# Kernel optimization log

Measured on AMD Instinct MI355X. Metric: run time of the kernel, lower is better.

## Reference

```python
import math
import jax, jax.numpy as jnp
from jax import lax

D_MODEL = 1024
BATCH = 4
SEQ = 8192
DEPTH = 4

GRID_W = 64
CTX_LEN = 256
N_MIXERS = 3
N_POOL_LAYERS = len(range(0, DEPTH, N_MIXERS))
N_DIFF_LAYERS = len(range(1, DEPTH, N_MIXERS))
N_NAT_LAYERS = len(range(2, DEPTH, N_MIXERS))
D_FF = ((8 * D_MODEL // 3 + 255) // 256) * 256
N_MOD = 9
POOL_WINDOWS = (2, 4, 8, 16)
POOL_GROUPS = len(POOL_WINDOWS)
POOL_GW = D_MODEL // POOL_GROUPS
DIFF_HEADS = 8
DIFF_HD = D_MODEL // DIFF_HEADS // 2
NAT_HEADS = 16
NAT_HD = D_MODEL // NAT_HEADS
NAT_WIN_ROWS = 8
NAT_WIN_COLS = 16
ROPE_THETA = 10000.0
Q_BLOCK = 128
NORM_EPS = 1e-6


def rms_norm(x, g):
    xf = x.astype(jnp.float32)
    y = xf * lax.rsqrt(jnp.mean(xf * xf, axis=-1, keepdims=True) + NORM_EPS)
    return (y * g.astype(jnp.float32)).astype(x.dtype)


def modulate(h, shift, scale):
    return h * (1 + scale) + shift


def swiglu(h, w_in, w_out):
    g, u = jnp.split(h @ w_in, 2, axis=-1)
    return (jax.nn.silu(g) * u) @ w_out


def ffn_step(s, g, shift, scale, gate, w_in, w_out):
    return s + 0.5 * gate * swiglu(modulate(rms_norm(s, g), shift, scale), w_in, w_out)


def pool_mix(h, w, scale):
    b, n, d = h.shape
    hf = h.astype(jnp.float32)
    cs = jnp.concatenate([jnp.zeros((b, 1, d), jnp.float32), jnp.cumsum(hf, axis=1)], axis=1)
    t = jnp.arange(n)
    outs = []
    for gi, win in enumerate(POOL_WINDOWS):
        lo = jnp.clip(t - win // 2, 0, n - 1)
        hi = jnp.clip(t - win // 2 + win - 1, 0, n - 1)
        sl = slice(gi * POOL_GW, (gi + 1) * POOL_GW)
        csg = cs[:, :, sl]
        mean = (csg[:, hi + 1] - csg[:, lo]) / (hi - lo + 1).astype(jnp.float32)[None, :, None]
        outs.append(mean - hf[:, :, sl])
    diff = jnp.stack(outs, axis=2).astype(h.dtype)
    y = jnp.einsum('bngc,gce->bnge', diff, w).reshape(b, n, d)
    return y * scale


def axial_angles(n):
    t = jnp.arange(n)
    rows = (t // GRID_W).astype(jnp.float32)
    cols = (t % GRID_W).astype(jnp.float32)
    per_axis = DIFF_HD // 2
    inv = ROPE_THETA ** (-jnp.arange(0, per_axis, 2, dtype=jnp.float32) / per_axis)
    return rows[:, None] * inv, cols[:, None] * inv


def rotate(x, ang):
    m = x.shape[-1] // 2
    x1, x2 = x[..., :m], x[..., m:]
    cos, sin = jnp.cos(ang), jnp.sin(ang)
    return jnp.concatenate([x1 * cos - x2 * sin, x2 * cos + x1 * sin], axis=-1)


def rope_2d(x, row_ang, col_ang):
    shape = (1, x.shape[1]) + (1,) * (x.ndim - 3) + (row_ang.shape[-1],)
    ra, ca = row_ang.reshape(shape), col_ang.reshape(shape)
    xf = x.astype(jnp.float32)
    half = x.shape[-1] // 2
    out = jnp.concatenate([rotate(xf[..., :half], ra), rotate(xf[..., half:], ca)], axis=-1)
    return out.astype(x.dtype)


def diff_attention(h_lat, h_ctx, w_qkv, lam, subln_g, w_o, lam_init, want_ctx):
    b, n, d = h_lat.shape
    scale = DIFF_HD ** -0.5

    def proj(h):
        q, k, v = jnp.split(h @ w_qkv, 3, axis=-1)
        s = h.shape[:2]
        return (q.reshape(s + (DIFF_HEADS, 2, DIFF_HD)), k.reshape(s + (DIFF_HEADS, 2, DIFF_HD)),
                v.reshape(s + (DIFF_HEADS, 2 * DIFF_HD)))

    q_l, k_l, v_l = proj(h_lat)
    q_c, k_c, v_c = proj(h_ctx)
    ra, ca = axial_angles(n)
    q_l = rope_2d(q_l, ra, ca)
    k_l = rope_2d(k_l, ra, ca)
    lf = lam.astype(jnp.float32)
    lam_full = jnp.exp(jnp.sum(lf[0] * lf[1])) - jnp.exp(jnp.sum(lf[2] * lf[3])) + lam_init

    def attend(q, k, v):
        s = jnp.einsum('bqhjd,bkhjd->bhjqk', q, k).astype(jnp.float32) * scale
        p = jax.nn.softmax(s, axis=-1)
        a = p[:, :, 0] - lam_full * p[:, :, 1]
        return jnp.einsum('bhqk,bkhe->bqhe', a.astype(v.dtype), v)

    k_all = jnp.concatenate([k_l, k_c], axis=1)
    v_all = jnp.concatenate([v_l, v_c], axis=1)
    nb = n // Q_BLOCK
    q_blocks = jnp.moveaxis(q_l.reshape(b, nb, Q_BLOCK, DIFF_HEADS, 2, DIFF_HD), 1, 0)
    o_l = lax.map(lambda qb: attend(qb, k_all, v_all), q_blocks)
    o_l = jnp.moveaxis(o_l, 0, 1).reshape(b, n, DIFF_HEADS, 2 * DIFF_HD)

    def finish(o):
        o = rms_norm(o, subln_g) * (1 - lam_init)
        return o.reshape(o.shape[:2] + (d,)) @ w_o

    out_l = finish(o_l)
    out_c = finish(attend(q_c, k_c, v_c)) if want_ctx else None
    return out_l, out_c


def neighbourhood_attention(h_lat, h_ctx, w_qkv, b_qkv, rpb, w_o, b_o, want_ctx):
    b, n, d = h_lat.shape
    n_rows = n // GRID_W
    wr = min(NAT_WIN_ROWS, n_rows)
    wc = min(NAT_WIN_COLS, GRID_W)
    scale = NAT_HD ** -0.5

    def proj(h):
        q, k, v = jnp.split(h @ w_qkv + b_qkv, 3, axis=-1)
        s = h.shape[:2] + (NAT_HEADS, NAT_HD)
        return q.reshape(s) * scale, k.reshape(s), v.reshape(s)

    q_l, k_l, v_l = proj(h_lat)
    q_c, k_c, v_c = proj(h_ctx)
    gshape = (b, n_rows, GRID_W, NAT_HEADS, NAT_HD)
    k_g = k_l.reshape(gshape)
    v_g = v_l.reshape(gshape)
    q_rows = jnp.moveaxis(q_l.reshape(gshape), 1, 0)
    qcol = jnp.arange(GRID_W)
    col_start = jnp.clip(qcol - wc // 2, 0, GRID_W - wc)
    col_idx = col_start[:, None] + jnp.arange(wc)[None, :]
    col_off = col_idx - qcol[:, None] + (NAT_WIN_COLS - 1)

    def row_block(args):
        r, q = args
        rs = jnp.clip(r - wr // 2, 0, n_rows - wr)
        k_band = lax.dynamic_slice_in_dim(k_g, rs, wr, axis=1)
        v_band = lax.dynamic_slice_in_dim(v_g, rs, wr, axis=1)
        k_win = k_band[:, :, col_idx]
        v_win = v_band[:, :, col_idx]
        row_off = rs + jnp.arange(wr) - r + (NAT_WIN_ROWS - 1)
        bias = rpb[:, row_off[:, None, None], col_off[None, :, :]]
        bias = jnp.transpose(bias, (0, 2, 1, 3)).astype(jnp.float32)
        s_win = jnp.einsum('bqhd,bwqchd->bhqwc', q, k_win).astype(jnp.float32) + bias[None]
        s_ctx = jnp.einsum('bqhd,bkhd->bhqk', q, k_c).astype(jnp.float32)
        s = jnp.concatenate([s_win.reshape(b, NAT_HEADS, GRID_W, wr * wc), s_ctx], axis=-1)
        p = jax.nn.softmax(s, axis=-1).astype(v_win.dtype)
        p_win = p[..., :wr * wc].reshape(b, NAT_HEADS, GRID_W, wr, wc)
        p_ctx = p[..., wr * wc:]
        return (jnp.einsum('bhqwc,bwqchd->bqhd', p_win, v_win)
                + jnp.einsum('bhqk,bkhd->bqhd', p_ctx, v_c))

    o = lax.map(row_block, (jnp.arange(n_rows), q_rows))
    out_l = jnp.moveaxis(o, 0, 1).reshape(b, n, d) @ w_o + b_o
    out_c = None
    if want_ctx:
        s = jnp.einsum('bqhd,bkhd->bhqk', q_c, k_c).astype(jnp.float32)
        p = jax.nn.softmax(s, axis=-1).astype(v_c.dtype)
        o_c = jnp.einsum('bhqk,bkhd->bqhd', p, v_c)
        out_c = o_c.reshape(o_c.shape[0], o_c.shape[1], d) @ w_o + b_o
    return out_l, out_c


def setup_inputs(seed: int = 0) -> dict:
    key = jax.random.key(seed)
    ks = jax.random.split(key, 24)
    D = D_MODEL

    def nrm(k, shape, std):
        return jax.random.normal(k, shape, jnp.float32) * std

    return {
        'x': nrm(ks[0], (BATCH, SEQ, D), 1.0),
        'c': nrm(ks[1], (BATCH, D), 1.0),
        'ctx': nrm(ks[2], (BATCH, CTX_LEN, D), 1.0),
        'c_ctx': nrm(ks[3], (D,), 1.0),
        'ada_w': nrm(ks[4], (DEPTH, D, N_MOD * D), 0.5 * D ** -0.5),
        'ada_b': nrm(ks[5], (DEPTH, N_MOD * D), 0.01),
        'norm_g': 1.0 + nrm(ks[6], (DEPTH, 3, D), 0.1),
        'ffn_w_in': nrm(ks[7], (DEPTH, 2, D, 2 * D_FF), D ** -0.5),
        'ffn_w_out': nrm(ks[8], (DEPTH, 2, D_FF, D), D_FF ** -0.5),
        'pool_w': nrm(ks[9], (N_POOL_LAYERS, POOL_GROUPS, POOL_GW, POOL_GW), POOL_GW ** -0.5),
        'pool_scale': 1.0 + nrm(ks[10], (N_POOL_LAYERS, D), 0.1),
        'diff_w_qkv': nrm(ks[11], (N_DIFF_LAYERS, D, 3 * D), D ** -0.5),
        'diff_lam': nrm(ks[12], (N_DIFF_LAYERS, 4, DIFF_HD), 0.1),
        'diff_subln_g': 1.0 + nrm(ks[13], (N_DIFF_LAYERS, 2 * DIFF_HD), 0.1),
        'diff_w_o': nrm(ks[14], (N_DIFF_LAYERS, D, D), D ** -0.5),
        'nat_w_qkv': nrm(ks[15], (N_NAT_LAYERS, D, 3 * D), D ** -0.5),
        'nat_b_qkv': nrm(ks[16], (N_NAT_LAYERS, 3 * D), 0.01),
        'nat_rpb': nrm(ks[17], (N_NAT_LAYERS, NAT_HEADS, 2 * NAT_WIN_ROWS - 1, 2 * NAT_WIN_COLS - 1), 0.1),
        'nat_w_o': nrm(ks[18], (N_NAT_LAYERS, D, D), D ** -0.5),
        'nat_b_o': nrm(ks[19], (N_NAT_LAYERS, D), 0.01),
        'final_g': 1.0 + nrm(ks[20], (D,), 0.1),
    }


def reference(x, c, ctx, c_ctx, ada_w, ada_b, norm_g, ffn_w_in, ffn_w_out, pool_w, pool_scale,
              diff_w_qkv, diff_lam, diff_subln_g, diff_w_o, nat_w_qkv, nat_b_qkv, nat_rpb,
              nat_w_o, nat_b_o, final_g):
    xc = ctx
    s_c = jax.nn.silu(c)
    s_cc = jax.nn.silu(c_ctx)
    for i in range(DEPTH):
        kind = i % N_MIXERS
        j = i // N_MIXERS
        last = i == DEPTH - 1
        update_ctx = not last
        ctx_needed = update_ctx or kind != 0
        mx = jnp.split((s_c @ ada_w[i] + ada_b[i])[:, None, :], N_MOD, axis=-1)
        mc = jnp.split((s_cc @ ada_w[i] + ada_b[i])[None, None, :], N_MOD, axis=-1)
        x = ffn_step(x, norm_g[i, 0], mx[0], mx[1], mx[2], ffn_w_in[i, 0], ffn_w_out[i, 0])
        if ctx_needed:
            xc = ffn_step(xc, norm_g[i, 0], mc[0], mc[1], mc[2], ffn_w_in[i, 0], ffn_w_out[i, 0])
        hx = modulate(rms_norm(x, norm_g[i, 1]), mx[3], mx[4])
        hc = modulate(rms_norm(xc, norm_g[i, 1]), mc[3], mc[4]) if ctx_needed else None
        if kind == 0:
            ox = pool_mix(hx, pool_w[j], pool_scale[j])
            oc = pool_mix(hc, pool_w[j], pool_scale[j]) if update_ctx else None
        elif kind == 1:
            lam_init = 0.8 - 0.6 * math.exp(-0.3 * i)
            ox, oc = diff_attention(hx, hc, diff_w_qkv[j], diff_lam[j], diff_subln_g[j], diff_w_o[j],
                                    lam_init, update_ctx)
        else:
            ox, oc = neighbourhood_attention(hx, hc, nat_w_qkv[j], nat_b_qkv[j], nat_rpb[j],
                                             nat_w_o[j], nat_b_o[j], update_ctx)
        x = x + mx[5] * ox
        if update_ctx:
            xc = xc + mc[5] * oc
        x = ffn_step(x, norm_g[i, 2], mx[6], mx[7], mx[8], ffn_w_in[i, 1], ffn_w_out[i, 1])
        if update_ctx:
            xc = ffn_step(xc, norm_g[i, 2], mc[6], mc[7], mc[8], ffn_w_in[i, 1], ffn_w_out[i, 1])
    return rms_norm(x, final_g)
```

## Files before the change

### kernel.hip

```cpp
#include <hip/hip_runtime.h>
#include <hip/hip_cooperative_groups.h>
#include <cstdio>
#include <cstdint>
namespace cg = cooperative_groups;

#define LAS __attribute__((address_space(3)))
typedef unsigned short bf16_t;
typedef short bf16x8 __attribute__((ext_vector_type(8)));
typedef short s16x4 __attribute__((ext_vector_type(4)));
typedef float f32x2 __attribute__((ext_vector_type(2)));
typedef float f32x4 __attribute__((ext_vector_type(4)));
typedef float f32x16 __attribute__((ext_vector_type(16)));
typedef unsigned u32x2 __attribute__((ext_vector_type(2)));
typedef _Float16 h16_t;
typedef _Float16 f16x4 __attribute__((ext_vector_type(4)));
typedef _Float16 f16x8 __attribute__((ext_vector_type(8)));
typedef float f32x8 __attribute__((ext_vector_type(8)));
typedef unsigned u32x4 __attribute__((ext_vector_type(4)));

constexpr int DM = 1024, NB = 4, SEQ = 8192, CTXL = 256, DFF = 2816, NMODV = 9 * 1024;
constexpr int TL = NB * SEQ, TC = NB * CTXL, TA = TL + TC;
constexpr float NORM_EPS = 1e-6f;
constexpr float LOG2E = 1.4426950408889634f;
constexpr float QSCALE = 0.125f * LOG2E;
// ... 407 lines not shown
        f32x4 v[4]; float ss = 0.f;
#pragma unroll
        for (int jj = 0; jj < 2; ++jj) { const f32x8 xf = __builtin_convertvector(*(const f16x8*)(xr + 512 * jj + 8 * F.lane), f32x8);
            v[2 * jj] = (f32x4){xf[0], xf[1], xf[2], xf[3]}; v[2 * jj + 1] = (f32x4){xf[4], xf[5], xf[6], xf[7]}; }
        if (part != nullptr && row >= TL) {
            const float* pr = part + (size_t)(row - TL) * (11 * DM) + 8 * F.lane;
            f32x4 s[4];
#pragma unroll
            for (int j = 0; j < 4; ++j) s[j] = (f32x4){0.f, 0.f, 0.f, 0.f};
#pragma unroll 1
            for (int sl = 0; sl < 11; ++sl) {
#pragma unroll
                for (int j = 0; j < 4; ++j) s[j] = s[j] + *(const f32x4*)(pr + sl * DM + 512 * (j >> 1) + 4 * (j & 1));
            }
#pragma unroll
            for (int j = 0; j < 4; ++j) v[j] = v[j] + s[j] * (*(const f32x4*)(pgate + 512 * (j >> 1) + 8 * F.lane + 4 * (j & 1)) * 0.5f);
#pragma unroll
            for (int jj = 0; jj < 2; ++jj) { const f32x8 o = (f32x8){v[2 * jj][0], v[2 * jj][1], v[2 * jj][2], v[2 * jj][3], v[2 * jj + 1][0], v[2 * jj + 1][1], v[2 * jj + 1][2], v[2 * jj + 1][3]};
                const f16x8 oh = __builtin_convertvector(o, f16x8);
                *(f16x8*)(xr + 512 * jj + 8 * F.lane) = oh;
                const f32x8 back = __builtin_convertvector(oh, f32x8);
                v[2 * jj] = (f32x4){back[0], back[1], back[2], back[3]}; v[2 * jj + 1] = (f32x4){back[4], back[5], back[6], back[7]}; }
        }
#pragma unroll
        for (int j = 0; j < 4; ++j) ss += (v[j][0] * v[j][0] + v[j][1] * v[j][1]) + (v[j][2] * v[j][2] + v[j][3] * v[j][3]);
        const float r = 1.0f / sqrtf(wave_sum(ss) * (1.0f / DM) + NORM_EPS);
        bf16_t* o = H + (size_t)row * DM;
#pragma unroll
        for (int jj = 0; jj < 2; ++jj) { const f32x4 y0 = v[2 * jj] * r * gm[2 * jj] + sh[2 * jj], y1 = v[2 * jj + 1] * r * gm[2 * jj + 1] + sh[2 * jj + 1];
            u32x4 w; w.x = cvt_pk_bf16(y0[0], y0[1]); w.y = cvt_pk_bf16(y0[2], y0[3]); w.z = cvt_pk_bf16(y1[0], y1[1]); w.w = cvt_pk_bf16(y1[2], y1[3]);
            *(u32x4*)(o + 512 * jj + 8 * F.lane) = w; }
    }
}
__device__ __forceinline__ void final_norm_phase(const Ctx& F0, const h16_t* x, const float* g, float* out) {
    Ctx F = F0; F.refresh();
    const int gw = F.bid * 8 + F.wave, NGW = F.G * 8;
    f32x4 gv[4];
#pragma unroll
    for (int j = 0; j < 4; ++j) gv[j] = *(const f32x4*)(g + 512 * (j >> 1) + 8 * F.lane + 4 * (j & 1));
    for (int row = gw; row < TL; row += NGW) {
        const h16_t* xr = x + (size_t)row * DM;
        f32x4 v[4]; float ss = 0.f;
#pragma unroll
        for (int jj = 0; jj < 2; ++jj) { const f32x8 xf = __builtin_convertvector(*(const f16x8*)(xr + 512 * jj + 8 * F.lane), f32x8);
            v[2 * jj] = (f32x4){xf[0], xf[1], xf[2], xf[3]}; v[2 * jj + 1] = (f32x4){xf[4], xf[5], xf[6], xf[7]}; }
#pragma unroll
        for (int j = 0; j < 4; ++j) ss += (v[j][0] * v[j][0] + v[j][1] * v[j][1]) + (v[j][2] * v[j][2] + v[j][3] * v[j][3]);
        const float r = 1.0f / sqrtf(wave_sum(ss) * (1.0f / DM) + NORM_EPS);
#pragma unroll
        for (int j = 0; j < 4; ++j) *(f32x4*)(out + (size_t)row * DM + 512 * (j >> 1) + 8 * F.lane + 4 * (j & 1)) = v[j] * r * gv[j];
    }
}

__device__ __forceinline__ void bf8_to_f(const u32x4 w, float (&f)[8]) {
    f[0] = __uint_as_float(w.x << 16); f[1] = __uint_as_float(w.x & 0xffff0000u); f[2] = __uint_as_float(w.y << 16); f[3] = __uint_as_float(w.y & 0xffff0000u);
    f[4] = __uint_as_float(w.z << 16); f[5] = __uint_as_float(w.z & 0xffff0000u); f[6] = __uint_as_float(w.w << 16); f[7] = __uint_as_float(w.w & 0xffff0000u);
}
__device__ __forceinline__ void pool_diff_phase(const Ctx& F0, const bf16_t* H, bf16_t* Dd, int T) {
    Ctx F = F0; F.refresh();
    const int gw = F.bid * 8 + F.wave, NGW = F.G * 8;
    const int NI = (T >> 4) * 2;
    for (int it = gw; it < NI; it += NGW) {
        const int row0 = (it >> 1) << 4, col = (it & 1) * 512 + F.lane * 8;
        const int grp = col >> 8, win = 2 << grp, hw = win >> 1;
        int seq0, n;
        if (row0 < TL) { seq0 = row0 & ~(SEQ - 1); n = SEQ; } else { seq0 = TL + ((row0 - TL) & ~(CTXL - 1)); n = CTXL; }
        const bf16_t* base = H + (size_t)seq0 * DM + col;
        const int t0 = row0 - seq0;
        int lo = (t0 - hw) > 0 ? (t0 - hw) : 0, hi = (t0 + hw - 1) < (n - 1) ? (t0 + hw - 1) : (n - 1);
        float s[8];
#pragma unroll
        for (int i = 0; i < 8; ++i) s[i] = 0.f;
        for (int rr = lo; rr <= hi; ++rr) { float f[8]; bf8_to_f(*(const u32x4*)(base + (size_t)rr * DM), f);
#pragma unroll
            for (int i = 0; i < 8; ++i) s[i] += f[i]; }
        for (int k = 0; k < 16; ++k) {
            const int t = t0 + k;
            const int nlo = (t - hw) > 0 ? (t - hw) : 0, nhi = (t + hw - 1) < (n - 1) ? (t + hw - 1) : (n - 1);
            if (nlo > lo) { float f[8]; bf8_to_f(*(const u32x4*)(base + (size_t)lo * DM), f);
#pragma unroll
                for (int i = 0; i < 8; ++i) s[i] -= f[i]; }
            if (nhi > hi) { float f[8]; bf8_to_f(*(const u32x4*)(base + (size_t)nhi * DM), f);
#pragma unroll
                for (int i = 0; i < 8; ++i) s[i] += f[i]; }
            lo = nlo; hi = nhi;
            const float inv = 1.0f / (float)(hi - lo + 1);
            float c[8]; bf8_to_f(*(const u32x4*)(base + (size_t)t * DM), c);
            u32x4 ov; ov.x = cvt_pk_bf16(s[0] * inv - c[0], s[1] * inv - c[1]); ov.y = cvt_pk_bf16(s[2] * inv - c[2], s[3] * inv - c[3]);
            ov.z = cvt_pk_bf16(s[4] * inv - c[4], s[5] * inv - c[5]); ov.w = cvt_pk_bf16(s[6] * inv - c[6], s[7] * inv - c[7]);
            *(u32x4*)(Dd + (size_t)(row0 + k) * DM + col) = ov;
        }
    }
}

template <int KROWB> __device__ __forceinline__ int kswz(int key) { return KROWB == 256 ? (key & 15) : ((key >> 1) & 7); }

constexpr float ATT_THR = 8.0f;
template <int NEB, int KROWB, int MASK>
__device__ __forceinline__ void attn_qk(const LAS unsigned char* Kt, int kchunk0, const bf16x8 (&qf)[4], f32x16 (&o)[NEB], f32x16& negm, float& mref, float& lrun, bool& first, int l31, int hi,
                                        const LAS float* brow, int qc, int cs, bf16x8 (&pb)[4]) {
    f32x16 s0, s1;
#pragma clang loop unroll(disable)
    for (;;) {
#pragma unroll
        for (int d0 = 0; d0 < 4; ++d0) {
            const int ch = kchunk0 + 2 * d0 + hi;
            const int k0 = l31, k1 = 32 + l31;
            const bf16x8 a0 = *(const LAS bf16x8*)(Kt + k0 * KROWB + ((ch ^ kswz<KROWB>(k0)) << 4));
            const bf16x8 a1 = *(const LAS bf16x8*)(Kt + k1 * KROWB + ((ch ^ kswz<KROWB>(k1)) << 4));
            if (d0 == 0) { s0 = __builtin_amdgcn_mfma_f32_32x32x16_bf16(a0, qf[0], negm, 0, 0, 0); s1 = __builtin_amdgcn_mfma_f32_32x32x16_bf16(a1, qf[0], negm, 0, 0, 0); }
            else { s0 = __builtin_amdgcn_mfma_f32_32x32x16_bf16(a0, qf[d0], s0, 0, 0, 0); s1 = __builtin_amdgcn_mfma_f32_32x32x16_bf16(a1, qf[d0], s1, 0, 0, 0); }
        }
        if (MASK == 1) {
#pragma unroll
            for (int r = 0; r < 16; ++r) {
                const int kc0 = (r & 3) + 8 * (r >> 2) + 4 * hi, kc1 = kc0 + 32;
                const bool v0 = (unsigned)(kc0 - cs) < 16u, v1 = (unsigned)(kc1 - cs) < 16u;
                const int i0 = v0 ? (kc0 - qc + 15) : 0, i1 = v1 ? (kc1 - qc + 15) : 0;
                const float b0 = brow[i0], b1 = brow[i1];
                s0[r] = v0 ? s0[r] + b0 : NEG_BIG; s1[r] = v1 ? s1[r] + b1 : NEG_BIG;
            }
        }
        float mx = fmaxf(fmaxf(s0[0], s1[0]), fmaxf(s0[1], s1[1]));
#pragma unroll
        for (int r = 2; r < 16; r += 2) mx = fmaxf(fmaxf(mx, s0[r]), fmaxf(s1[r], fmaxf(s0[r + 1], s1[r + 1])));
        mx = fmaxf(mx, __shfl_xor(mx, 32));
        if (__builtin_expect(!(first || __any(mx > ATT_THR)), 1)) break;
        const float dl = first ? mx : fmaxf(mx, 0.f);
        const float f = first ? 1.0f : __builtin_amdgcn_exp2f(-dl);
        first = false;
        mref += dl; lrun *= f;
#pragma unroll
        for (int r = 0; r < 16; ++r) negm[r] = -mref;
#pragma unroll
        for (int eb = 0; eb < NEB; ++eb)
#pragma unroll
            for (int r = 0; r < 16; ++r) o[eb][r] *= f;
        asm volatile("" : "+v"(negm));
    }
#pragma unroll
    for (int r = 0; r < 16; ++r) { s0[r] = __builtin_amdgcn_exp2f(s0[r]); s1[r] = __builtin_amdgcn_exp2f(s1[r]); }
    float ps = s0[0] + s1[0];
#pragma unroll
    for (int r = 1; r < 16; ++r) { ps += s0[r]; ps += s1[r]; }
    lrun += ps;
    {
        u32x4 w;
        w.x = cvt_pk_bf16(s0[0], s0[1]); w.y = cvt_pk_bf16(s0[2], s0[3]); w.z = cvt_pk_bf16(s0[4], s0[5]); w.w = cvt_pk_bf16(s0[6], s0[7]); pb[0] = __builtin_bit_cast(bf16x8, w);
        w.x = cvt_pk_bf16(s0[8], s0[9]); w.y = cvt_pk_bf16(s0[10], s0[11]); w.z = cvt_pk_bf16(s0[12], s0[13]); w.w = cvt_pk_bf16(s0[14], s0[15]); pb[1] = __builtin_bit_cast(bf16x8, w);
        w.x = cvt_pk_bf16(s1[0], s1[1]); w.y = cvt_pk_bf16(s1[2], s1[3]); w.z = cvt_pk_bf16(s1[4], s1[5]); w.w = cvt_pk_bf16(s1[6], s1[7]); pb[2] = __builtin_bit_cast(bf16x8, w);
        w.x = cvt_pk_bf16(s1[8], s1[9]); w.y = cvt_pk_bf16(s1[10], s1[11]); w.z = cvt_pk_bf16(s1[12], s1[13]); w.w = cvt_pk_bf16(s1[14], s1[15]); pb[3] = __builtin_bit_cast(bf16x8, w);
    }
}
template <int KROWB>
__device__ __forceinline__ float attn_max(const LAS unsigned char* Kt, int kchunk0, const bf16x8 (&qf)[4], int l31, int hi) {
    f32x16 s0, s1;
#pragma unroll
    for (int r = 0; r < 16; ++r) { s0[r] = 0.f; s1[r] = 0.f; }
#pragma unroll
    for (int d0 = 0; d0 < 4; ++d0) {
        const int ch = kchunk0 + 2 * d0 + hi;
        const int k0 = l31, k1 = 32 + l31;
        const bf16x8 a0 = *(const LAS bf16x8*)(Kt + k0 * KROWB + ((ch ^ kswz<KROWB>(k0)) << 4));
        const bf16x8 a1 = *(const LAS bf16x8*)(Kt + k1 * KROWB + ((ch ^ kswz<KROWB>(k1)) << 4));
        s0 = __builtin_amdgcn_mfma_f32_32x32x16_bf16(a0, qf[d0], s0, 0, 0, 0); s1 = __builtin_amdgcn_mfma_f32_32x32x16_bf16(a1, qf[d0], s1, 0, 0, 0);
    }
    float mx = fmaxf(fmaxf(s0[0], s1[0]), fmaxf(s0[1], s1[1]));
#pragma unroll
    for (int r = 2; r < 16; r += 2) mx = fmaxf(fmaxf(mx, s0[r]), fmaxf(s1[r], fmaxf(s0[r + 1], s1[r + 1])));
    return fmaxf(mx, __shfl_xor(mx, 32));
}
template <int NEB, int KROWB, int MASK>
__device__ __forceinline__ void attn_qk_fast(const LAS unsigned char* Kt, int kchunk0, const bf16x8 (&qf)[4], const f32x16& negm, float& lrun, int l31, int hi,
                                             const LAS float* brow, int qc, int cs, bf16x8 (&pb)[4]) {
    f32x16 s0, s1;
#pragma unroll
    for (int d0 = 0; d0 < 4; ++d0) {
        const int ch = kchunk0 + 2 * d0 + hi;
        const int k0 = l31, k1 = 32 + l31;
        const bf16x8 a0 = *(const LAS bf16x8*)(Kt + k0 * KROWB + ((ch ^ kswz<KROWB>(k0)) << 4));
        const bf16x8 a1 = *(const LAS bf16x8*)(Kt + k1 * KROWB + ((ch ^ kswz<KROWB>(k1)) << 4));
        if (d0 == 0) { s0 = __builtin_amdgcn_mfma_f32_32x32x16_bf16(a0, qf[0], negm, 0, 0, 0); s1 = __builtin_amdgcn_mfma_f32_32x32x16_bf16(a1, qf[0], negm, 0, 0, 0); }
        else { s0 = __builtin_amdgcn_mfma_f32_32x32x16_bf16(a0, qf[d0], s0, 0, 0, 0); s1 = __builtin_amdgcn_mfma_f32_32x32x16_bf16(a1, qf[d0], s1, 0, 0, 0); }
    }
    if (MASK == 1) {
#pragma unroll
        for (int r = 0; r < 16; ++r) {
            const int kc0 = (r & 3) + 8 * (r >> 2) + 4 * hi, kc1 = kc0 + 32;
            const bool v0 = (unsigned)(kc0 - cs) < 16u, v1 = (unsigned)(kc1 - cs) < 16u;
            const int i0 = v0 ? (kc0 - qc + 15) : 0, i1 = v1 ? (kc1 - qc + 15) : 0;
            const float b0 = brow[i0], b1 = brow[i1];
            s0[r] = v0 ? s0[r] + b0 : NEG_BIG; s1[r] = v1 ? s1[r] + b1 : NEG_BIG;
        }
    }
#pragma unroll
    for (int r = 0; r < 16; ++r) { s0[r] = __builtin_amdgcn_exp2f(s0[r]); s1[r] = __builtin_amdgcn_exp2f(s1[r]); }
    float ps = s0[0] + s1[0];
#pragma unroll
    for (int r = 1; r < 16; ++r) { ps += s0[r]; ps += s1[r]; }
    lrun += ps;
    {
        u32x4 w;
        w.x = cvt_pk_bf16(s0[0], s0[1]); w.y = cvt_pk_bf16(s0[2], s0[3]); w.z = cvt_pk_bf16(s0[4], s0[5]); w.w = cvt_pk_bf16(s0[6], s0[7]); pb[0] = __builtin_bit_cast(bf16x8, w);
        w.x = cvt_pk_bf16(s0[8], s0[9]); w.y = cvt_pk_bf16(s0[10], s0[11]); w.z = cvt_pk_bf16(s0[12], s0[13]); w.w = cvt_pk_bf16(s0[14], s0[15]); pb[1] = __builtin_bit_cast(bf16x8, w);
        w.x = cvt_pk_bf16(s1[0], s1[1]); w.y = cvt_pk_bf16(s1[2], s1[3]); w.z = cvt_pk_bf16(s1[4], s1[5]); w.w = cvt_pk_bf16(s1[6], s1[7]); pb[2] = __builtin_bit_cast(bf16x8, w);
        w.x = cvt_pk_bf16(s1[8], s1[9]); w.y = cvt_pk_bf16(s1[10], s1[11]); w.z = cvt_pk_bf16(s1[12], s1[13]); w.w = cvt_pk_bf16(s1[14], s1[15]); pb[3] = __builtin_bit_cast(bf16x8, w);
    }
}
template <int NEB>
__device__ __forceinline__ void attn_pv(const LAS unsigned char* Vt, const bf16x8 (&pb)[4], f32x16 (&o)[NEB], int l31, int hi) {
    const int sw = (l31 >> 1) & 7;
    const LAS unsigned char* vrow = Vt + l31 * 128;
#pragma unroll
    for (int G = 0; G < 4; ++G) {
        const int coff = ((2 * G + hi) ^ sw) << 4;
#pragma unroll
        for (int eb = 0; eb < NEB; ++eb) {
            const bf16x8 vf = *(const LAS bf16x8*)(vrow + eb * 4096 + coff);
            o[eb] = __builtin_amdgcn_mfma_f32_32x32x16_bf16(vf, pb[G], o[eb], 0, 0, 0);
        }
    }
}

__device__ __forceinline__ void diff_attn_phase(const Ctx& F0, const bf16_t* Q, const bf16_t* Kb, const bf16_t* Vt, bf16_t* ATT, const float* lamp, const float* subg, float lam_init, bool want_ctx) {
    Ctx F = F0; F.refresh();
    const int l31 = F.lane & 31, hi = F.lane >> 5;
    const int sub = F.wave >> 1, j = F.wave & 1;
    float lam_full;
    { const float p01 = lamp[F.lane] * lamp[64 + F.lane], p23 = lamp[128 + F.lane] * lamp[192 + F.lane];
      lam_full = __expf(wave_sum(p01)) - __expf(wave_sum(p23)) + lam_init; }
    const int xcd = F.bid & 7, wi = F.bid >> 3, nwi = F.G >> 3;
    const int n_lat_rounds = (4 * 64 + nwi - 1) / nwi;
    const int total_rounds = n_lat_rounds + (want_ctx ? 1 : 0);
    for (int rd = 0; rd < total_rounds; ++rd) {
        int b, h, qrow0, ntile; bool is_ctx = false;
        if (rd < n_lat_rounds) {
            const int li = rd * nwi + wi; if (li >= 256) continue;
            const int bh = xcd + 8 * (li >> 6), qb = li & 63;
            b = bh >> 3; h = bh & 7; qrow0 = b * SEQ + qb * 128; ntile = 132;
        } else {
            if (F.bid >= 64) continue;
            b = F.bid >> 4; h = (F.bid >> 1) & 7; qrow0 = TL + b * CTXL + (F.bid & 1) * 128; ntile = 4; is_ctx = true;
        }
        const int krow_lat = b * SEQ, krow_ctx = TL + b * CTXL;
        bf16x8 qf[4];
        { const char* qbase = (const char*)Q + ((size_t)(qrow0 + sub * 32) * DM + h * 128 + j * 64) * 2;
          const unsigned qoff = (unsigned)(l31 * DM + hi * 8) * 2u;
#pragma unroll
          for (int d0 = 0; d0 < 4; ++d0) qf[d0] = *(const bf16x8*)(qbase + qoff + d0 * 32); }
        f32x16 o[4]; float lrun; f32x16 negm;
        const int kkey = F.tid >> 4, kch = F.tid & 15;
        const int ve = F.tid >> 3, vc = F.tid & 7;
        const unsigned kgoff = (unsigned)(kkey * DM + kch * 8) * 2u, vgoff = (unsigned)(ve * TA + vc * 8) * 2u;
        const unsigned klds = (unsigned)(kkey * 256 + ((kch ^ (kkey & 15)) << 4));
        const unsigned vsw = (unsigned)((ve >> 1) & 7);
        const unsigned vlds0 = (unsigned)(16384 + ve * 128 + (((2 * (vc >> 1)) ^ vsw) << 4) + (vc & 1) * 8), vlds1 = (unsigned)(16384 + ve * 128 + (((2 * (vc >> 1) + 1) ^ vsw) << 4) + (vc & 1) * 8);
        const char* kg_u = (const char*)Kb + (size_t)(h * 128) * 2;
        const char* vg_u = (const char*)Vt + (size_t)(h * 128) * TA * 2;
        u32x4 rk[2], rv[2];
#define DA_KROW(t) ((is_ctx || (t) >= 128) ? (krow_ctx + 64 * ((t) - (is_ctx ? 0 : 128))) : (krow_lat + 64 * (t)))
#define DA_LOAD(t) do { const int kr_ = DA_KROW(t); const char* kp_ = kg_u + (size_t)kr_ * (DM * 2); const char* vp_ = vg_u + (size_t)kr_ * 2; \
            rk[0] = *(const u32x4*)(kp_ + kgoff); rk[1] = *(const u32x4*)(kp_ + (size_t)(32 * DM * 2) + kgoff); \
            rv[0] = *(const u32x4*)(vp_ + vgoff); rv[1] = *(const u32x4*)(vp_ + (size_t)64 * TA * 2 + vgoff); } while (0)
#define DA_STORE(st) do { LAS unsigned char* sb_ = F.lds + (st) * 32768; \
            *(LAS u32x4*)(sb_ + klds) = rk[0]; *(LAS u32x4*)(sb_ + klds + 32 * 256) = rk[1]; \
            *(LAS u32x2*)(sb_ + vlds0) = (u32x2){rv[0].x, rv[0].y}; *(LAS u32x2*)(sb_ + vlds1) = (u32x2){rv[0].z, rv[0].w}; \
            *(LAS u32x2*)(sb_ + vlds0 + 64 * 128) = (u32x2){rv[1].x, rv[1].y}; *(LAS u32x2*)(sb_ + vlds1 + 64 * 128) = (u32x2){rv[1].z, rv[1].w}; } while (0)
        for (int attempt = 0; ; ++attempt) {
            const int nref = attempt == 0 ? 0 : ntile;
            float mrow = attempt == 0 ? 0.f : NEG_BIG;
            if (nref > 0) { DA_LOAD(0); DA_STORE(0); }
            __syncthreads();
            for (int t = 0; t < nref; ++t) {
                const bool more = (t + 1) < nref;
                if (more) DA_LOAD(t + 1);
                mrow = fmaxf(mrow, attn_max<256>(F.lds + (t & 1) * 32768, 8 * j, qf, l31, hi));
                if (more) DA_STORE((t + 1) & 1);
                __syncthreads();
            }
#pragma unroll
            for (int eb = 0; eb < 4; ++eb)
#pragma unroll
                for (int r = 0; r < 16; ++r) o[eb][r] = 0.f;
            lrun = 0.f;
#pragma unroll
            for (int r = 0; r < 16; ++r) negm[r] = -mrow;
            asm volatile("" : "+v"(negm));
            DA_LOAD(0); DA_STORE(0); DA_LOAD(1); DA_STORE(1);
            __syncthreads();
            for (int u = 0; u < (ntile >> 1); ++u) {
                const bool more = (u + 1) < (ntile >> 1);
                const int sl = (u & 1) * 2, nsl = sl ^ 2;
                bf16x8 pb[4];
                if (more) DA_LOAD(2 * u + 2);
                { const LAS unsigned char* kb = F.lds + sl * 32768;
                  attn_qk_fast<4, 256, 0>(kb, 8 * j, qf, negm, lrun, l31, hi, nullptr, 0, 0, pb);
                  attn_pv<4>(kb + 16384, pb, o, l31, hi);
                  if (more) { DA_STORE(nsl); DA_LOAD(2 * u + 3); } }
                { const LAS unsigned char* kb = F.lds + (sl + 1) * 32768;
                  attn_qk_fast<4, 256, 0>(kb, 8 * j, qf, negm, lrun, l31, hi, nullptr, 0, 0, pb);
                  attn_pv<4>(kb + 16384, pb, o, l31, hi);
                  if (more) DA_STORE(nsl + 1); }
                __syncthreads();
            }
            if (attempt == 1) break;
            const float lt0 = lrun + __shfl_xor(lrun, 32);
            const bool okw = __all(lt0 < 1.0e30f && lt0 > 1.0e-30f);
            LAS unsigned* okf = (LAS unsigned*)(F.lds + 131072 + 2048);
            if (F.lane == 0) okf[F.wave] = okw ? 1u : 0u;
            __syncthreads();
            unsigned allok = 1u;
#pragma unroll
            for (int w = 0; w < 8; ++w) allok &= okf[w];
            __syncthreads();
            if (__builtin_expect(allok != 0u, 1)) break;
        }
#undef DA_KROW
#undef DA_LOAD
#undef DA_STORE
        { const float lt = lrun + __shfl_xor(lrun, 32); const float inv = 1.0f / lt;
#pragma unroll
          for (int eb = 0; eb < 4; ++eb)
#pragma unroll
              for (int r = 0; r < 16; ++r) o[eb][r] *= inv; }
        LAS float* cb = (LAS float*)(F.lds + sub * 16384);
        if (j == 1) {
#pragma unroll
            for (int eb = 0; eb < 4; ++eb)
#pragma unroll
                for (int r = 0; r < 16; ++r) { const int e = 32 * eb + (r & 3) + 8 * (r >> 2) + 4 * hi; cb[e * 32 + l31] = o[eb][r]; }
        }
        __syncthreads();
        if (j == 0) {
            float ss = 0.f;
#pragma unroll
            for (int eb = 0; eb < 4; ++eb)
#pragma unroll
                for (int r = 0; r < 16; ++r) { const int e = 32 * eb + (r & 3) + 8 * (r >> 2) + 4 * hi; const float d = o[eb][r] - lam_full * cb[e * 32 + l31]; o[eb][r] = d; ss += d * d; }
            ss += __shfl_xor(ss, 32);
            const float rn = (1.0f - lam_init) / sqrtf(ss * (1.0f / 128.0f) + NORM_EPS);
            char* ob = (char*)ATT + ((size_t)(qrow0 + sub * 32) * DM + h * 128) * 2;
            const unsigned ooff = (unsigned)(l31 * DM + 4 * hi) * 2u;
#pragma unroll
            for (int eb = 0; eb < 4; ++eb)
#pragma unroll
                for (int g4 = 0; g4 < 4; ++g4) {
                    const int e = 32 * eb + 8 * g4 + 4 * hi;
                    bf16_t* op = (bf16_t*)(ob + ooff) - 4 * hi;
                    const f32x4 gv = *(const f32x4*)(subg + e);
                    u32x2 w; w.x = cvt_pk_bf16(o[eb][4 * g4] * rn * gv[0], o[eb][4 * g4 + 1] * rn * gv[1]); w.y = cvt_pk_bf16(o[eb][4 * g4 + 2] * rn * gv[2], o[eb][4 * g4 + 3] * rn * gv[3]);
                    *(u32x2*)(op + e) = w;
                }
        }
        __syncthreads();
    }
}

__device__ __forceinline__ void nat_attn_phase(const Ctx& F0, const bf16_t* Q, const bf16_t* Kb, const bf16_t* Vt, bf16_t* ATT, const float* rpb, bool want_ctx) {
    Ctx F = F0; F.refresh();
    const int l31 = F.lane & 31, hi = F.lane >> 5;
    const int NU = 2048 + (want_ctx ? 64 : 0);
    LAS float* rpbL = (LAS float*)(F.lds + 65536);
    for (int u = F.bid; u < NU; u += F.G) {
        int b, h, r0 = 0, qtok, nwin, lo = 0; bool is_ctx = false;
        if (u < 2048) { const int bh = u >> 5; b = bh >> 4; h = bh & 15; r0 = (u & 31) * 4;
            const int qr_ = r0 + (F.wave >> 1); qtok = b * SEQ + qr_ * 64 + (F.wave & 1) * 32 + l31;
            lo = (r0 - 4) < 0 ? 0 : ((r0 - 4) > 120 ? 120 : (r0 - 4));
            const int hi_r = ((r0 - 1) < 0 ? 0 : ((r0 - 1) > 120 ? 120 : (r0 - 1))) + 7; nwin = hi_r - lo + 1;
        } else { const int uc = u - 2048; b = uc >> 4; h = uc & 15; is_ctx = true; nwin = 0; qtok = TL + b * CTXL + F.wave * 32 + l31; }
        const int qr = r0 + (F.wave >> 1), half = F.wave & 1;
        const int rs = (qr - 4) < 0 ? 0 : ((qr - 4) > 120 ? 120 : (qr - 4));
        const int qc = half * 32 + l31;
        const int cs = (qc - 8) < 0 ? 0 : ((qc - 8) > 48 ? 48 : (qc - 8));
        if (F.tid < 480) { const int ro = F.tid >> 5, co = F.tid & 31; rpbL[F.tid] = co < 31 ? rpb[(h * 15 + ro) * 31 + co] * LOG2E : 0.f; }
        bf16x8 qf[4];
        { const bf16_t* qp = Q + (size_t)qtok * DM + h * 64 + hi * 8;
#pragma unroll
          for (int d0 = 0; d0 < 4; ++d0) qf[d0] = *(const bf16x8*)(qp + d0 * 16); }
        f32x16 o[2];
#pragma unroll
        for (int eb = 0; eb < 2; ++eb)
#pragma unroll
            for (int r = 0; r < 16; ++r) o[eb][r] = 0.f;
        float mref = 0.f, lrun = 0.f; f32x16 negm; bool first = true;
#pragma unroll
        for (int r = 0; r < 16; ++r) negm[r] = 0.f;
        const int ntile = nwin + 4;
        const int kkey = F.tid >> 3, kch = F.tid & 7;
        u32x4 rk, rv;
#define NA_KROW(t) ((t) < nwin ? (b * SEQ + (lo + (t)) * 64) : (TL + b * CTXL + 64 * ((t) - nwin)))
#define NA_LOAD(t) do { const int kr_ = NA_KROW(t); rk = *(const u32x4*)(Kb + (size_t)(kr_ + kkey) * DM + h * 64 + kch * 8); rv = *(const u32x4*)(Vt + (size_t)(h * 64 + kkey) * TA + kr_ + kch * 8); } while (0)
#define NA_STORE(st) do { LAS unsigned char* kb_ = F.lds + (st) * 16384; LAS unsigned char* vb_ = kb_ + 8192; \
            *(LAS u32x4*)(kb_ + kkey * 128 + ((kch ^ ((kkey >> 1) & 7)) << 4)) = rk; const int sw_ = (kkey >> 1) & 7; \
            *(LAS u32x2*)(vb_ + kkey * 128 + (((2 * (kch >> 1)) ^ sw_) << 4) + (kch & 1) * 8) = (u32x2){rv.x, rv.y}; *(LAS u32x2*)(vb_ + kkey * 128 + (((2 * (kch >> 1) + 1) ^ sw_) << 4) + (kch & 1) * 8) = (u32x2){rv.z, rv.w}; } while (0)
        NA_LOAD(0); NA_STORE(0);
        __syncthreads();
        for (int t = 0; t < ntile; ++t) {
            const bool more = (t + 1) < ntile;
            if (more) NA_LOAD(t + 1);
            const LAS unsigned char* kb = F.lds + (t & 1) * 16384;
            bf16x8 pb[4]; bool act = true;
            if (t < nwin) {
                const int kr = lo + t;
                act = (kr >= rs && kr < rs + 8);
                if (act) attn_qk<2, 128, 1>(kb, 0, qf, o, negm, mref, lrun, first, l31, hi, rpbL + (kr - qr + 7) * 32, qc, cs, pb);
            } else {
                attn_qk<2, 128, 0>(kb, 0, qf, o, negm, mref, lrun, first, l31, hi, nullptr, 0, 0, pb);
            }
            if (more) NA_STORE((t + 1) & 1);
            if (act) attn_pv<2>(kb + 8192, pb, o, l31, hi);
            __syncthreads();
        }
#undef NA_KROW
#undef NA_LOAD
#undef NA_STORE
        { const float lt = lrun + __shfl_xor(lrun, 32); const float inv = 1.0f / lt;
          bf16_t* op = ATT + (size_t)qtok * DM + h * 64;
#pragma unroll
          for (int eb = 0; eb < 2; ++eb)
#pragma unroll
              for (int g4 = 0; g4 < 4; ++g4) {
                  const int e = 32 * eb + 8 * g4 + 4 * hi;
                  u32x2 w; w.x = cvt_pk_bf16(o[eb][4 * g4] * inv, o[eb][4 * g4 + 1] * inv); w.y = cvt_pk_bf16(o[eb][4 * g4 + 2] * inv, o[eb][4 * g4 + 3] * inv);
                  *(u32x2*)(op + e) = w;
              } }
        (void)is_ctx;
    }
}

#define XB_TMO      128
#define XB_XCNT(j)  (256  + 64 * (j))
#define XB_XSUB(j)  (1280 + 64 * (j))
#define XB_XGEN(j)  (2304 + 64 * (j))
#define XB_TOP      3328
#define XB_TOPGEN   3392
#define XCD_BAR_WORDS 3456
#define XB_SPIN_CAP (1u << 22)
__device__ __forceinline__ unsigned xb_ld(unsigned* p)              { return __hip_atomic_load(p, __ATOMIC_RELAXED, __HIP_MEMORY_SCOPE_AGENT); }
__device__ __forceinline__ unsigned xb_add(unsigned* p, unsigned v) { return __hip_atomic_fetch_add(p, v, __ATOMIC_RELAXED, __HIP_MEMORY_SCOPE_AGENT); }
__device__ __forceinline__ unsigned xb_xcc_id() { return (unsigned)__builtin_amdgcn_s_getreg((3 << 11) | 20) & 0xFu; }
#define XB_SPIN(cond, bar) do { unsigned _sp = 0; while (cond) { __builtin_amdgcn_s_sleep(1); \
    if ((++_sp & 255u) == 0u) { if (xb_ld(&(bar)[XB_TMO])) break; if (_sp > XB_SPIN_CAP) { atomicAdd(&(bar)[XB_TMO], 1u); break; } } } } while (0)
struct XcdBarrier { unsigned* bar; unsigned x; volatile LAS unsigned* st; };
__device__ __forceinline__ void xcd_barrier_complete(unsigned* bar, unsigned x, unsigned G, unsigned& nloc, unsigned& nx) {
    unsigned sum, cnt, mine, sp = 0u;
    for (;;) {
        sum = 0u; cnt = 0u; mine = 0u;
#pragma unroll
        for (unsigned j = 0; j < 16; ++j) { const unsigned c = xb_ld(&bar[XB_XCNT(j)]); sum += c; cnt += (c > 0u) ? 1u : 0u; mine = (j == x) ? c : mine; }
        if (sum == G) break;
        __builtin_amdgcn_s_sleep(1);
        if ((++sp & 255u) == 0u) { if (xb_ld(&bar[XB_TMO])) break; if (sp > XB_SPIN_CAP) { atomicAdd(&bar[XB_TMO], 1u); break; } }
    }
    nloc = mine > 0u ? mine : 1u; nx = cnt > 0u ? cnt : 1u;
}
__device__ __forceinline__ void xcd_barrier(const XcdBarrier& b, int tid, unsigned G) {
    asm volatile("s_waitcnt vmcnt(0)" ::: "memory");
    __syncthreads();
    if (tid == 0) {
        unsigned* bar = b.bar;
        __builtin_amdgcn_s_waitcnt(0);
        unsigned nloc = b.st[0], nx = b.st[1];
        if (nloc == 0u) { xcd_barrier_complete(bar, b.x, G, nloc, nx); b.st[0] = nloc; b.st[1] = nx; }
        const unsigned old = xb_add(&bar[XB_XSUB(b.x)], 1u);
        const unsigned gen = old / nloc;
        if (old + 1u == (gen + 1u) * nloc) {
            __builtin_amdgcn_fence(__ATOMIC_RELEASE, "agent");
            asm volatile("s_waitcnt vmcnt(0)" ::: "memory");
            const unsigned og = xb_add(&bar[XB_TOP], 1u);
            const unsigned tg = og / nx;
            if (og + 1u == (tg + 1u) * nx) xb_add(&bar[XB_TOPGEN], 1u);
            else XB_SPIN(xb_ld(&bar[XB_TOPGEN]) == tg, bar);
            __builtin_amdgcn_fence(__ATOMIC_ACQUIRE, "agent");
            xb_add(&bar[XB_XGEN(b.x)], 1u);
            asm volatile("s_waitcnt vmcnt(0)" ::: "memory");
        } else {
            XB_SPIN(xb_ld(&bar[XB_XGEN(b.x)]) == gen, bar);
            __builtin_amdgcn_fence(__ATOMIC_ACQUIRE, "agent");
            asm volatile("s_waitcnt vmcnt(0)" ::: "memory");
        }
    }
    __syncthreads();
}

__global__ void __launch_bounds__(512, 2) fwd_megakernel(Args args) {
    extern __shared__ __attribute__((aligned(16))) unsigned char lds_raw[];
    cg::grid_group grid = cg::this_grid();
    Ctx F;
    F.lds = (LAS unsigned char*)lds_raw;
    F.wave_s = __builtin_amdgcn_readfirstlane((int)threadIdx.x >> 6);
    F.refresh();
    F.G = gridDim.x; F.bid = blockIdx.x;
    unsigned char* ws = args.ws;
    h16_t* X = (h16_t*)(ws + WS_X);
    bf16_t* H = (bf16_t*)(ws + WS_H);
    bf16_t* HID = (bf16_t*)(ws + WS_BIG);
    bf16_t* Qb = (bf16_t*)(ws + WS_BIG);
    bf16_t* Kb = (bf16_t*)(ws + WS_BIG + QKV_STRIDE);
    bf16_t* Vtb = (bf16_t*)(ws + WS_BIG + 2 * QKV_STRIDE);
    const float* mod = (const float*)(ws + WS_MOD);
    const float* rope = (const float*)(ws + WS_ROPE);
    const float* zeros = (const float*)(ws + WS_CONST); const float* ones = zeros + 3072; const float* halves = zeros + 4096;

    volatile LAS unsigned* xst = (volatile LAS unsigned*)(F.lds + LDS_BYTES - 64);
    if (F.tid < 16) xst[F.tid] = 0u;
    __syncthreads();
    XcdBarrier xbar; xbar.bar = (unsigned*)ws; xbar.x = xb_xcc_id(); xbar.st = xst;
    if (F.bid == 0) { for (int i = F.tid; i < 4096; i += 512) ((unsigned*)ws)[i] = 0u; }
#define GSYNC() do { Ctx Fs_ = F; Fs_.refresh(); xcd_barrier(xbar, Fs_.tid, (unsigned)F.G); } while (0)

    prologue_phase(F, args);
    grid.sync();
    if (F.tid == 0) (void)xb_add(&xbar.bar[XB_XCNT(xbar.x)], 1u);

    float* PART = (float*)(ws + WS_PART);
    for (int layer = 0; layer < 4; ++layer) {
        const int kind = layer % 3, jj = layer / 3;
        const bool pend_in = (layer >= 1 && layer <= 2);
        const bool last = (layer == 3);
        const bool update_ctx = !last;
        const int T = last ? TL : TA;
        const int Tp = layer < 2 ? TA : TL;
        const bool ctx_after = layer < 2;
        const float* modL = mod + (size_t)layer * 5 * NMODV;
        const float* ng = args.in[6] + (size_t)layer * 3 * DM;

        normmod_phase(F, X, T, ng, modL, 0, 1, H, pend_in ? PART : nullptr, mod + (size_t)(layer - 1) * 5 * NMODV + 4 * NMODV + 8 * 1024);
        GSYNC();
        { pg8::Gemm g{H, (const bf16_t*)(ws + WS_WIN) + (size_t)(layer * 2) * 5632 * 1024, DM, DM, DM, 0};
          pg8::StaticOrder S; S.init(T, 5632, F.G, F.bid);
          pg8::EpiSwiglu E{HID, DFF};
          for (int rep = 0; rep < REP_G1; ++rep) pg8::gemm_phase<pg8::EpiSwiglu>(F.lds, F.wave_s, g, S, E); }
        GSYNC();
        { const bf16_t* Wt = (const bf16_t*)(ws + WS_WOUT) + (size_t)(layer * 2) * 1024 * DFF;
          { pg8::Gemm g{HID, Wt, DFF, DFF, DFF, 0};
            pg8::StaticOrder S; S.init(TL, DM, F.G, F.bid);
            pg8::EpiResid E{X, modL + 2 * 1024, zeros, halves};
            pg8::gemm_phase<pg8::EpiResid>(F.lds, F.wave_s, g, S, E); }
          if (T > TL) {
            pg8::Gemm g{HID, Wt, DFF, DFF, 256, 0};
            pg8::StaticOrder S; S.init(TC, 44 * 256, F.G, F.bid, 128);
            pg8::EpiPartial E{PART, 11 * DM};
            pg8::gemm_phase<pg8::EpiPartial, 4, 512>(F.lds, F.wave_s, g, S, E); } }
        GSYNC();

        normmod_phase(F, X, T, ng + DM, modL, 3, 4, H, T > TL ? PART : nullptr, modL + 4 * NMODV + 2 * 1024);
        GSYNC();
        if (kind == 0) {
            bf16_t* Dd = Qb;
            pool_diff_phase(F, H, Dd, Tp);
            GSYNC();
            { pg8::Gemm g{Dd, (const bf16_t*)(ws + WS_WPOOL) + (size_t)jj * 1024 * 256, DM, 256, 256, 512};
              pg8::StaticOrder S; S.init(Tp, DM, F.G, F.bid);
              pg8::EpiResid E{X, modL + 5 * 1024, zeros, args.in[10] + (size_t)jj * DM};
              pg8::gemm_phase<pg8::EpiResid>(F.lds, F.wave_s, g, S, E); }
            GSYNC();
        } else {
            const bf16_t* Wqkv = (const bf16_t*)(ws + WS_WQKV) + (size_t)(kind - 1) * 3072 * 1024;
            { pg8::Gemm g{H, Wqkv, DM, DM, DM, 0};
              pg8::StaticOrder S; S.init(T, 2048, F.G, F.bid);
              pg8::EpiQK E{Qb, Kb, rope, kind == 2 ? args.in[16] : zeros, kind - 1};
              pg8::gemm_phase<pg8::EpiQK>(F.lds, F.wave_s, g, S, E); }
            { pg8::Gemm g{Wqkv + (size_t)2048 * 1024, H, DM, DM, DM, 0};
              pg8::StaticOrder S; S.init(DM, T, F.G, (F.bid + (F.G >> 1)) % F.G);
// ... 63 lines not shown
```

Baseline: 7.875 ms.

## Use fixed-reference softmax in neighbourhood attention with overflow-checked fallback pass

Neighbourhood attention now runs a single pass with a fixed zero max reference through attn_qk_fast, which skips the online rescaling of the output accumulators. After that pass every wave checks whether the row sums stayed finite and nonzero, and the result is combined across the block through LDS. If any row fails, the block runs a second pass: it first computes the exact row max with attn_max, now extended to apply the relative position bias and the mask, and then recomputes the attention. This trades a small block-wide vote and an occasional full rerun for cheaper per-tile softmax work.

```diff
diff --git a/kernel.hip b/kernel.hip
--- a/kernel.hip
+++ b/kernel.hip
@@ -583,8 +583,8 @@
         w.x = cvt_pk_bf16(s1[8], s1[9]); w.y = cvt_pk_bf16(s1[10], s1[11]); w.z = cvt_pk_bf16(s1[12], s1[13]); w.w = cvt_pk_bf16(s1[14], s1[15]); pb[3] = __builtin_bit_cast(bf16x8, w);
     }
 }
-template <int KROWB>
-__device__ __forceinline__ float attn_max(const LAS unsigned char* Kt, int kchunk0, const bf16x8 (&qf)[4], int l31, int hi) {
+template <int KROWB, int MASK = 0>
+__device__ __forceinline__ float attn_max(const LAS unsigned char* Kt, int kchunk0, const bf16x8 (&qf)[4], int l31, int hi, const LAS float* brow = nullptr, int qc = 0, int cs = 0) {
     f32x16 s0, s1;
 #pragma unroll
     for (int r = 0; r < 16; ++r) { s0[r] = 0.f; s1[r] = 0.f; }
@@ -595,6 +595,16 @@
         const bf16x8 a0 = *(const LAS bf16x8*)(Kt + k0 * KROWB + ((ch ^ kswz<KROWB>(k0)) << 4));
         const bf16x8 a1 = *(const LAS bf16x8*)(Kt + k1 * KROWB + ((ch ^ kswz<KROWB>(k1)) << 4));
         s0 = __builtin_amdgcn_mfma_f32_32x32x16_bf16(a0, qf[d0], s0, 0, 0, 0); s1 = __builtin_amdgcn_mfma_f32_32x32x16_bf16(a1, qf[d0], s1, 0, 0, 0);
+    }
+    if (MASK == 1) {
+#pragma unroll
+        for (int r = 0; r < 16; ++r) {
+            const int kc0 = (r & 3) + 8 * (r >> 2) + 4 * hi, kc1 = kc0 + 32;
+            const bool v0 = (unsigned)(kc0 - cs) < 16u, v1 = (unsigned)(kc1 - cs) < 16u;
+            const int i0 = v0 ? (kc0 - qc + 15) : 0, i1 = v1 ? (kc1 - qc + 15) : 0;
+            const float b0 = brow[i0], b1 = brow[i1];
+            s0[r] = v0 ? s0[r] + b0 : NEG_BIG; s1[r] = v1 ? s1[r] + b1 : NEG_BIG;
+        }
     }
     float mx = fmaxf(fmaxf(s0[0], s1[0]), fmaxf(s0[1], s1[1]));
 #pragma unroll
@@ -808,14 +818,7 @@
         { const bf16_t* qp = Q + (size_t)qtok * DM + h * 64 + hi * 8;
 #pragma unroll
           for (int d0 = 0; d0 < 4; ++d0) qf[d0] = *(const bf16x8*)(qp + d0 * 16); }
-        f32x16 o[2];
-#pragma unroll
-        for (int eb = 0; eb < 2; ++eb)
-#pragma unroll
-            for (int r = 0; r < 16; ++r) o[eb][r] = 0.f;
-        float mref = 0.f, lrun = 0.f; f32x16 negm; bool first = true;
-#pragma unroll
-        for (int r = 0; r < 16; ++r) negm[r] = 0.f;
+        f32x16 o[2]; float lrun; f32x16 negm;
         const int ntile = nwin + 4;
         const int kkey = F.tid >> 3, kch = F.tid & 7;
         u32x4 rk, rv;
@@ -824,23 +827,62 @@
 #define NA_STORE(st) do { LAS unsigned char* kb_ = F.lds + (st) * 16384; LAS unsigned char* vb_ = kb_ + 8192; \
             *(LAS u32x4*)(kb_ + kkey * 128 + ((kch ^ ((kkey >> 1) & 7)) << 4)) = rk; const int sw_ = (kkey >> 1) & 7; \
             *(LAS u32x2*)(vb_ + kkey * 128 + (((2 * (kch >> 1)) ^ sw_) << 4) + (kch & 1) * 8) = (u32x2){rv.x, rv.y}; *(LAS u32x2*)(vb_ + kkey * 128 + (((2 * (kch >> 1) + 1) ^ sw_) << 4) + (kch & 1) * 8) = (u32x2){rv.z, rv.w}; } while (0)
-        NA_LOAD(0); NA_STORE(0);
-        __syncthreads();
-        for (int t = 0; t < ntile; ++t) {
-            const bool more = (t + 1) < ntile;
-            if (more) NA_LOAD(t + 1);
-            const LAS unsigned char* kb = F.lds + (t & 1) * 16384;
-            bf16x8 pb[4]; bool act = true;
-            if (t < nwin) {
-                const int kr = lo + t;
-                act = (kr >= rs && kr < rs + 8);
-                if (act) attn_qk<2, 128, 1>(kb, 0, qf, o, negm, mref, lrun, first, l31, hi, rpbL + (kr - qr + 7) * 32, qc, cs, pb);
-            } else {
-                attn_qk<2, 128, 0>(kb, 0, qf, o, negm, mref, lrun, first, l31, hi, nullptr, 0, 0, pb);
-            }
-            if (more) NA_STORE((t + 1) & 1);
-            if (act) attn_pv<2>(kb + 8192, pb, o, l31, hi);
+        for (int attempt = 0; ; ++attempt) {
+            float mrow = attempt == 0 ? 0.f : NEG_BIG;
+            if (attempt > 0) {
+                NA_LOAD(0); NA_STORE(0);
+                __syncthreads();
+                for (int t = 0; t < ntile; ++t) {
+                    const bool more = (t + 1) < ntile;
+                    if (more) NA_LOAD(t + 1);
+                    const LAS unsigned char* kb = F.lds + (t & 1) * 16384;
+                    if (t < nwin) {
+                        const int kr = lo + t;
+                        if (kr >= rs && kr < rs + 8) mrow = fmaxf(mrow, attn_max<128, 1>(kb, 0, qf, l31, hi, rpbL + (kr - qr + 7) * 32, qc, cs));
+                    } else {
+                        mrow = fmaxf(mrow, attn_max<128, 0>(kb, 0, qf, l31, hi));
+                    }
+                    if (more) NA_STORE((t + 1) & 1);
+                    __syncthreads();
+                }
+            }
+#pragma unroll
+            for (int eb = 0; eb < 2; ++eb)
+#pragma unroll
+                for (int r = 0; r < 16; ++r) o[eb][r] = 0.f;
+            lrun = 0.f;
+#pragma unroll
+            for (int r = 0; r < 16; ++r) negm[r] = -mrow;
+            asm volatile("" : "+v"(negm));
+            NA_LOAD(0); NA_STORE(0);
             __syncthreads();
+            for (int t = 0; t < ntile; ++t) {
+                const bool more = (t + 1) < ntile;
+                if (more) NA_LOAD(t + 1);
+                const LAS unsigned char* kb = F.lds + (t & 1) * 16384;
+                bf16x8 pb[4]; bool act = true;
+                if (t < nwin) {
+                    const int kr = lo + t;
+                    act = (kr >= rs && kr < rs + 8);
+                    if (act) attn_qk_fast<2, 128, 1>(kb, 0, qf, negm, lrun, l31, hi, rpbL + (kr - qr + 7) * 32, qc, cs, pb);
+                } else {
+                    attn_qk_fast<2, 128, 0>(kb, 0, qf, negm, lrun, l31, hi, nullptr, 0, 0, pb);
+                }
+                if (more) NA_STORE((t + 1) & 1);
+                if (act) attn_pv<2>(kb + 8192, pb, o, l31, hi);
+                __syncthreads();
+            }
+            if (attempt == 1) break;
+            const float lt0 = lrun + __shfl_xor(lrun, 32);
+            const bool okw = __all(lt0 < 1.0e30f && lt0 > 1.0e-30f);
+            LAS unsigned* okf = (LAS unsigned*)(F.lds + 65536 + 2048);
+            if (F.lane == 0) okf[F.wave] = okw ? 1u : 0u;
+            __syncthreads();
+            unsigned allok = 1u;
+#pragma unroll
+            for (int w = 0; w < 8; ++w) allok &= okf[w];
+            __syncthreads();
+            if (__builtin_expect(allok != 0u, 1)) break;
         }
 #undef NA_KROW
 #undef NA_LOAD
```

New measurement: 7.818 ms. No clear change (-0.7%).
